# Kernel optimization log

Hardware: AMD Instinct MI355X
Metric: run time of the kernel (lower is better)

## Reference

```python
"""Hybrid chunk-causal streaming-encoder trunk (YOCO-style dual path).

Layers 0..N_A-1 use a multi-scale causal pooling mixer (PoolFormer style, four
channel groups with trailing windows 2/4/8/16, cumulative-sum form, minus the
token, per-group linear map, per-channel scale) widened Mamba-block style with a
SiLU gate path. After the last pooling layer, ONE shared K/V is projected from the
residual stream and reused by every later differential-attention layer
(Diff-Transformer: two softmax maps per head, difference weighted by a learned
lambda, per-head RMSNorm, (1 - lambda_init) scaling), again with a SiLU gate path.
Every layer is a single sub-layer with sandwich RMSNorm and adaLN shift/scale/gate
from the per-sequence conditioning vector c. Attention uses the block-causal chunk
mask (CHUNK frames per chunk) and no positional encoding.

Inputs:  x (BATCH, SEQ, D_MODEL) float32, c (BATCH, D_MODEL) float32, weights.
Output:  (BATCH, SEQ, D_MODEL).
"""
import math
import jax, jax.numpy as jnp
from jax import lax

D_MODEL = 1024
BATCH = 16
SEQ = 2048
DEPTH = 4

CHUNK = 64
Q_BLOCK = 128
N_A = DEPTH // 2
N_B = DEPTH - N_A
EXPAND_A = 2
E_A = EXPAND_A * D_MODEL
POOL_WINDOWS = (2, 4, 8, 16)
N_POOL_GROUPS = len(POOL_WINDOWS)
G_A = E_A // N_POOL_GROUPS
N_HEADS_B = D_MODEL // 128
HEAD_DIM_B = 64
V_DIM_B = 2 * HEAD_DIM_B
QK_B = N_HEADS_B * 2 * HEAD_DIM_B
E_B = N_HEADS_B * V_DIM_B
EPS = 1e-6
SUBLN_EPS = 1e-5


def lambda_init_fn(layer_idx):
    return 0.8 - 0.6 * math.exp(-0.3 * layer_idx)


def rms_norm(x, g, eps=EPS):
    xf = x.astype(jnp.float32)
    y = xf * lax.rsqrt(jnp.mean(xf * xf, axis=-1, keepdims=True) + eps)
    return (y * g.astype(jnp.float32)).astype(x.dtype)


def modulate(h, shift, scale):
    return h * (1.0 + scale[:, None, :]) + shift[:, None, :]


def pool_mixer(h, w_in, w_group, ch_scale, w_out):
    """Multi-scale trailing-window pooling mixer with SiLU gate path."""
    B, S, _ = h.shape
    u, z = jnp.split(h @ w_in, 2, axis=-1)
    uf = u.astype(jnp.float32).reshape(B, S, N_POOL_GROUPS, G_A)
    cs = jnp.cumsum(uf, axis=1)
    cs = jnp.concatenate([jnp.zeros_like(cs[:, :1]), cs], axis=1)
    t = jnp.arange(S)
    pooled = []
    for g, w in enumerate(POOL_WINDOWS):
        lo = jnp.maximum(t + 1 - w, 0)
        cnt = jnp.minimum(t + 1, w).astype(jnp.float32)
        win_sum = cs[:, 1:, g] - jnp.take(cs[:, :, g], lo, axis=1)
        pooled.append(win_sum / cnt[None, :, None])
    pooled = jnp.stack(pooled, axis=2) - uf
    mixed = jnp.einsum('bsgi,gio->bsgo', pooled.astype(u.dtype), w_group)
    mixed = mixed.reshape(B, S, E_A) * ch_scale
    return (mixed * jax.nn.silu(z)) @ w_out


def shared_kv(x, kv_norm, kv_shift, kv_scale, w_kv):
    B, S, _ = x.shape
    hk = modulate(rms_norm(x, kv_norm), kv_shift, kv_scale)
    kv = hk @ w_kv
    k = kv[..., :QK_B].reshape(B, S, N_HEADS_B, 2, HEAD_DIM_B)
    v = kv[..., QK_B:].reshape(B, S, N_HEADS_B, V_DIM_B)
    return k, v


def diff_attention(h, k, v, w_in, lam_vec, subln_g, w_out, lam_init):
    """Differential attention over the shared K/V with block-causal chunk mask."""
    B, S, _ = h.shape
    q, z = jnp.split(h @ w_in, 2, axis=-1)
    q = q.reshape(B, S, N_HEADS_B, 2, HEAD_DIM_B)
    lv = lam_vec.astype(jnp.float32)
    lam = jnp.exp(jnp.sum(lv[0] * lv[1])) - jnp.exp(jnp.sum(lv[2] * lv[3])) + lam_init
    n_blk = S // Q_BLOCK
    qb = q.reshape(B, n_blk, Q_BLOCK, N_HEADS_B, 2, HEAD_DIM_B).transpose(1, 0, 2, 3, 4, 5)
    key_chunk = jnp.arange(S) // CHUNK
    sm_scale = HEAD_DIM_B ** -0.5

    def block(args):
        q_i, i = args
        s = jnp.einsum('bqhcd,bkhcd->bhcqk', q_i, k).astype(jnp.float32) * sm_scale
        q_chunk = (i * Q_BLOCK + jnp.arange(Q_BLOCK)) // CHUNK
        mask = key_chunk[None, :] <= q_chunk[:, None]
        p = jax.nn.softmax(jnp.where(mask, s, -jnp.inf), axis=-1)
        a = p[:, :, 0] - lam * p[:, :, 1]
        return jnp.einsum('bhqk,bkhv->bqhv', a.astype(v.dtype), v)

    o = lax.map(block, (qb, jnp.arange(n_blk)))
    o = o.transpose(1, 0, 2, 3, 4).reshape(B, S, N_HEADS_B, V_DIM_B)
    o = rms_norm(o, subln_g, SUBLN_EPS) * (1.0 - lam_init)
    y = o.reshape(B, S, E_B) * jax.nn.silu(z)
    return y @ w_out


def setup_inputs(seed: int = 0) -> dict:
    key = jax.random.key(seed)
    ks = jax.random.split(key, 20)
    f32 = jnp.float32
    D = D_MODEL

    def nrm(k, shape, s):
        return jax.random.normal(k, shape, f32) * s

    return {
        "x": nrm(ks[0], (BATCH, SEQ, D), 1.0),
        "c": nrm(ks[1], (BATCH, D), 1.0),
        "ada_w": nrm(ks[2], (DEPTH, D, 3 * D), 0.5 * D ** -0.5),
        "ada_b": nrm(ks[3], (DEPTH, 3 * D), 0.02),
        "norm_pre": 1.0 + nrm(ks[4], (DEPTH, D), 0.05),
        "norm_post": 1.0 + nrm(ks[5], (DEPTH, D), 0.05),
        "a_w_in": nrm(ks[6], (N_A, D, 2 * E_A), D ** -0.5),
        "a_w_group": nrm(ks[7], (N_A, N_POOL_GROUPS, G_A, G_A), G_A ** -0.5),
        "a_scale": 1.0 + nrm(ks[8], (N_A, E_A), 0.1),
        "a_w_out": nrm(ks[9], (N_A, E_A, D), E_A ** -0.5),
        "kv_norm": 1.0 + nrm(ks[10], (D,), 0.05),
        "kv_ada_w": nrm(ks[11], (D, 2 * D), 0.5 * D ** -0.5),
        "kv_ada_b": nrm(ks[12], (2 * D,), 0.02),
        "w_kv": nrm(ks[13], (D, QK_B + E_B), D ** -0.5),
        "b_w_in": nrm(ks[14], (N_B, D, QK_B + E_B), D ** -0.5),
        "b_lambda": nrm(ks[15], (N_B, 4, HEAD_DIM_B), 0.1),
        "b_subln": 1.0 + nrm(ks[16], (N_B, V_DIM_B), 0.05),
        "b_w_out": nrm(ks[17], (N_B, E_B, D), E_B ** -0.5),
    }


def reference(x, c, ada_w, ada_b, norm_pre, norm_post, a_w_in, a_w_group, a_scale,
              a_w_out, kv_norm, kv_ada_w, kv_ada_b, w_kv, b_w_in, b_lambda, b_subln,
              b_w_out):
    cond = jax.nn.silu(c)
    k = v = None
    for l in range(DEPTH):
        shift, scale, gate = jnp.split(cond @ ada_w[l] + ada_b[l], 3, axis=-1)
        h = modulate(rms_norm(x, norm_pre[l]), shift, scale)
        if l < N_A:
            y = pool_mixer(h, a_w_in[l], a_w_group[l], a_scale[l], a_w_out[l])
        else:
            if l == N_A:
                kv_shift, kv_scale = jnp.split(cond @ kv_ada_w + kv_ada_b, 2, axis=-1)
                k, v = shared_kv(x, kv_norm, kv_shift, kv_scale, w_kv)
            j = l - N_A
            y = diff_attention(h, k, v, b_w_in[j], b_lambda[j], b_subln[j], b_w_out[j],
                               lambda_init_fn(l))
        x = x + gate[:, None, :] * rms_norm(y, norm_post[l])
    return x
```

## Files before the change

kernel.hip:

```cpp
#include <hip/hip_runtime.h>
#include <hip/hip_cooperative_groups.h>
#include <cstdio>
#include <cstdint>
#include <cmath>
namespace cg = cooperative_groups;

#define LAS __attribute__((address_space(3)))
typedef unsigned short bf16_t;
typedef short bf16x8 __attribute__((ext_vector_type(8)));
typedef short s16x4 __attribute__((ext_vector_type(4)));
typedef float f32x4 __attribute__((ext_vector_type(4)));
typedef float f32x16 __attribute__((ext_vector_type(16)));
typedef unsigned u32x4 __attribute__((ext_vector_type(4)));
typedef unsigned u32x2 __attribute__((ext_vector_type(2)));

constexpr int M = 32768, D = 1024, SEQ = 2048, NB = 16;
constexpr float EPS = 1e-6f, SUBLN_EPS = 1e-5f;
constexpr float C2 = 0.125f * 1.4426950408889634f;

constexpr size_t MiB = 1u << 20;
constexpr size_t WS_WA = 0;
constexpr size_t WS_WOUT = 16 * MiB;
constexpr size_t WS_WKV = 24 * MiB;
constexpr size_t WS_WBIN = 28 * MiB;
// ... 204 lines not shown
        const bf16_t* H5 = (const bf16_t*)(ws + WS_H5);
        const bf16_t* h = H5; const bf16_t* hk = H5 + (size_t)M * 1024;
        bf16_t* Kb = (bf16_t*)(ws + WS_H5 + 2 * SLOT); bf16_t* Vt = (bf16_t*)(ws + WS_H5 + 3 * SLOT); bf16_t* Qb = (bf16_t*)(ws + WS_H5 + 4 * SLOT);
        const bf16_t* Wkv = (const bf16_t*)(ws + WS_WKV);
        u.mode = 0; u.aux = nullptr; u.scale = 1.f; u.ldc = 1024; u.bjs = 128;
        if (L < 1024) {
            const int pm = (L >> 5) * 4 + (L & 3), pn = (L >> 2) & 7;
            u.A = (const char*)(h + (size_t)pm * 256 * 1024); u.B = (const char*)(Wbin + (size_t)pn * 256 * 1024);
            if (pn < 4) { u.O = Qb + (size_t)pm * 256 * 1024 + pn * 256; u.scale = C2; } else { u.O = Zbuf + (size_t)pm * 256 * 1024 + (pn - 4) * 256; }
        } else if (L < 1536) {
            L -= 1024; const int pm = (L >> 5) * 8 + (L & 7), pn = (L >> 3) & 3;
            u.A = (const char*)(hk + (size_t)pm * 256 * 1024); u.B = (const char*)(Wkv + (size_t)pn * 256 * 1024);
            u.O = Kb + ((size_t)((pm >> 3) * 8 + 2 * pn) * 2048 + (pm & 7) * 256) * 128; u.ldc = 128; u.bjs = 2048 * 128;
        } else {
            L -= 1536; const int pn = (L >> 5) * 8 + (L & 7), pm = (L >> 3) & 3;
            u.A = (const char*)(Wkv + (size_t)(1024 + pm * 256) * 1024); u.B = (const char*)(hk + (size_t)pn * 256 * 1024);
            u.O = Vt + ((size_t)((pn >> 3) * 8 + 2 * pm) * 128) * 2048 + (pn & 7) * 256; u.ldc = 2048;
        }
        return true;
    }
};

__device__ __forceinline__ void transpose_item(const float* W, int ldw, int K, bf16_t* WT, LAS float* scr, int kb, int nb, int lane) {
    const int k0 = 64 * kb, n0 = 32 * nb;
    float tv[32];
#pragma unroll
    for (int i = 0; i < 32; ++i) { const int kk = 2 * i + (lane >> 5); tv[i] = W[(size_t)(k0 + kk) * ldw + n0 + (lane & 31)]; }
#pragma unroll
    for (int i = 0; i < 32; ++i) { const int kk = 2 * i + (lane >> 5); scr[kk * 33 + (lane & 31)] = tv[i]; }
    asm volatile("s_waitcnt lgkmcnt(0)" ::: "memory");
    const int c = lane & 7;
#pragma unroll
    for (int j = 0; j < 4; ++j) { const int n = (lane >> 3) + 8 * j; const LAS float* s = scr + (8 * c) * 33 + n;
        u32x4 o; o.x = cvt_pk_bf16(s[0 * 33], s[1 * 33]); o.y = cvt_pk_bf16(s[2 * 33], s[3 * 33]); o.z = cvt_pk_bf16(s[4 * 33], s[5 * 33]); o.w = cvt_pk_bf16(s[6 * 33], s[7 * 33]);
        *(u32x4*)(WT + (size_t)(n0 + n) * K + k0 + 8 * c) = o; }
    asm volatile("s_waitcnt lgkmcnt(0)" ::: "memory");
}

__device__ __forceinline__ void phase_p0a(const Args& a, LAS unsigned char* lds, int G, int vcu, const bool do_gemv, const int it_lo, const int it_hi) {
    const int tid = threadIdx.x, lane = tid & 63, wave = __builtin_amdgcn_readfirstlane(tid >> 6);
    unsigned char* ws = a.ws;
    LAS float* cl = (LAS float*)lds;
    LAS float* red = (LAS float*)(lds + 65536);
    bool cl_ready = false;
    for (int T = vcu; T < (do_gemv ? 224 : 0); T += G) {
        if (!cl_ready) {
            for (int e = tid; e < 16 * 1024; e += 512) cl[e] = silu_f(a.in[1][e]);
            cl_ready = true;
        }
        __syncthreads();
        const int n0 = T * 64; const float* W; const float* bias; float* out; int ldw;
        if (n0 < 12288) { const int l = n0 / 3072, nn = n0 % 3072; W = a.in[2] + (size_t)l * 1024 * 3072 + nn; ldw = 3072; bias = a.in[3] + l * 3072 + nn; out = (float*)(ws + WS_ADA) + (size_t)l * 16 * 3072 + nn; }
        else { const int nn = n0 - 12288; W = a.in[11] + nn; ldw = 2048; bias = a.in[12] + nn; out = (float*)(ws + WS_KVADA) + nn; }
        float acc[16];
#pragma unroll
        for (int b = 0; b < 16; ++b) acc[b] = 0.f;
        const int kbeg = wave * 128;
#pragma unroll 2
        for (int k = kbeg; k < kbeg + 128; k += 4) {
            const float w0 = W[(size_t)(k + 0) * ldw + lane], w1 = W[(size_t)(k + 1) * ldw + lane], w2 = W[(size_t)(k + 2) * ldw + lane], w3 = W[(size_t)(k + 3) * ldw + lane];
#pragma unroll
            for (int b = 0; b < 16; ++b) { const f32x4 cv = *(const LAS f32x4*)(cl + b * 1024 + k); acc[b] += (cv.x * w0 + cv.y * w1) + (cv.z * w2 + cv.w * w3); }
        }
#pragma unroll
        for (int b = 0; b < 16; ++b) red[(wave * 16 + b) * 64 + lane] = acc[b];
        __syncthreads();
#pragma unroll
        for (int bb = 0; bb < 2; ++bb) { const int b = wave + 8 * bb; float s = bias[lane];
#pragma unroll
            for (int w = 0; w < 8; ++w) s += red[(w * 16 + b) * 64 + lane];
            out[(size_t)b * ldw + lane] = s; }
    }
    __syncthreads();
    LAS float* scr = (LAS float*)(lds + wave * 8448);
    const int gw = vcu * 8 + wave, NGW = G * 8;
    bf16_t* WA = (bf16_t*)(ws + WS_WA); bf16_t* WOUT = (bf16_t*)(ws + WS_WOUT); bf16_t* WKV = (bf16_t*)(ws + WS_WKV);
    bf16_t* WBIN = (bf16_t*)(ws + WS_WBIN); bf16_t* WBOUT = (bf16_t*)(ws + WS_WBOUT); bf16_t* WGT = (bf16_t*)(ws + WS_WGT); bf16_t* WU = (bf16_t*)(ws + WS_WU);
    for (int it = it_lo + gw; it < it_hi; it += NGW) {
        int r = it;
        if (r < 2048) { const int l = r >> 10; r &= 1023;
            transpose_item(a.in[6] + (size_t)l * 1024 * 4096 + 2048, 4096, 1024, WA + (size_t)l * 4096 * 1024 + (size_t)2048 * 1024, scr, r >> 6, r & 63, lane); continue; } r -= 2048;
        if (r < 2048) { const int l = r >> 10; r &= 1023;
            transpose_item(a.in[9] + (size_t)l * 2048 * 1024, 1024, 2048, WOUT + (size_t)l * 1024 * 2048, scr, r >> 5, r & 31, lane); continue; } r -= 2048;
        if (r < 1024) { transpose_item(a.in[13], 2048, 1024, WKV, scr, r >> 6, r & 63, lane); continue; } r -= 1024;
        if (r < 2048) { const int j = r >> 10; r &= 1023;
            transpose_item(a.in[14] + (size_t)j * 1024 * 2048, 2048, 1024, WBIN + (size_t)j * 2048 * 1024, scr, r >> 6, r & 63, lane); continue; } r -= 2048;
        if (r < 1024) { const int j = r >> 9; r &= 511;
            transpose_item(a.in[17] + (size_t)j * 1024 * 1024, 1024, 1024, WBOUT + (size_t)j * 1024 * 1024, scr, r >> 5, r & 31, lane); continue; } r -= 1024;
        if (r < 1024) { const int lg = r >> 7; r &= 127;
            transpose_item(a.in[7] + (size_t)lg * 512 * 512, 512, 512, WGT + (size_t)lg * 512 * 512, scr, r >> 4, r & 15, lane); continue; } r -= 1024;
        {
            const int l = r >> 10, k = r & 1023; const float* src = a.in[6] + ((size_t)l * 1024 + k) * 4096;
#pragma unroll
            for (int q = 0; q < 4; ++q) { const int col = q * 512 + lane * 8; const f32x4 v0 = *(const f32x4*)(src + col), v1 = *(const f32x4*)(src + col + 4);
                u32x4 o; o.x = cvt_pk_bf16(v0.x, v0.y); o.y = cvt_pk_bf16(v0.z, v0.w); o.z = cvt_pk_bf16(v1.x, v1.y); o.w = cvt_pk_bf16(v1.z, v1.w);
                *(u32x4*)(WU + ((size_t)(l * 4 + q) * 1024 + k) * 512 + lane * 8) = o; }
        }
    }
}

struct RowP { f32x4 gp[4], sc[4], sh[4]; };
__device__ __forceinline__ void load_rowp(RowP& P, const float* ada_prev  , const float* npost, const float* ada_next, const float* npre, int lane) {
#pragma unroll
    for (int j = 0; j < 4; ++j) {
        const int col = 4 * lane + 256 * j;
        if (ada_prev) P.gp[j] = *(const f32x4*)(ada_prev + 2048 + col) * *(const f32x4*)(npost + col); else P.gp[j] = (f32x4){0.f, 0.f, 0.f, 0.f};
        if (ada_next) { P.sc[j] = *(const f32x4*)(npre + col) * (*(const f32x4*)(ada_next + 1024 + col) + 1.0f); P.sh[j] = *(const f32x4*)(ada_next + col); }
        else { P.sc[j] = (f32x4){0.f, 0.f, 0.f, 0.f}; P.sh[j] = P.sc[j]; }
    }
}
struct RowIn { f32x4 x[4]; u32x2 y[4]; };
template <bool XBF = false>
__device__ __forceinline__ void row_load(RowIn& R, const void* xrow_, const bf16_t* yrow, int lane) {
    if (XBF) { const bf16_t* xrow = (const bf16_t*)xrow_;
#pragma unroll
        for (int j = 0; j < 4; ++j) { const u32x2 w = *(const u32x2*)(xrow + 4 * lane + 256 * j); R.x[j] = (f32x4){bf_lo(w.x), bf_hi(w.x), bf_lo(w.y), bf_hi(w.y)}; }
    } else { const float* xrow = (const float*)xrow_;
#pragma unroll
        for (int j = 0; j < 4; ++j) R.x[j] = *(const f32x4*)(xrow + 4 * lane + 256 * j); }
    if (yrow) {
#pragma unroll
        for (int j = 0; j < 4; ++j) R.y[j] = *(const u32x2*)(yrow + 4 * lane + 256 * j);
    }
}
__device__ __forceinline__ float row_compute(f32x4 (&xv)[4], const RowIn& R, bool has_y, const RowP& P) {
#pragma unroll
    for (int j = 0; j < 4; ++j) xv[j] = R.x[j];
    if (has_y) {
        f32x4 yv[4]; float s = 0.f;
#pragma unroll
        for (int j = 0; j < 4; ++j) { const u32x2 w = R.y[j]; yv[j] = (f32x4){bf_lo(w.x), bf_hi(w.x), bf_lo(w.y), bf_hi(w.y)};
            s += (yv[j].x * yv[j].x + yv[j].y * yv[j].y) + (yv[j].z * yv[j].z + yv[j].w * yv[j].w); }
        const float ry = __builtin_amdgcn_rsqf(wave_sum(s) * (1.f / 1024.f) + EPS);
#pragma unroll
        for (int j = 0; j < 4; ++j) xv[j] = xv[j] + P.gp[j] * (yv[j] * ry);
    }
    float s2 = 0.f;
#pragma unroll
    for (int j = 0; j < 4; ++j) s2 += (xv[j].x * xv[j].x + xv[j].y * xv[j].y) + (xv[j].z * xv[j].z + xv[j].w * xv[j].w);
    return __builtin_amdgcn_rsqf(wave_sum(s2) * (1.f / 1024.f) + EPS);
}
__device__ __forceinline__ float row_update(f32x4 (&xv)[4], const float* xrow, const bf16_t* yrow, const RowP& P, int lane) {
    RowIn R; row_load(R, xrow, yrow, lane); return row_compute(xv, R, yrow != nullptr, P);
}

template <bool XOB> __device__ __forceinline__ void phase_e_pool(const float* xold, const bf16_t* y, void* xnew_, const float* ada_prev_all  , const float* npost,
                                             const float* ada_next_all, const float* npre, bf16_t* H5, LAS unsigned char* lds, int G, int vcu) {
    const int tid = threadIdx.x, lane = tid & 63, wave = __builtin_amdgcn_readfirstlane(tid >> 6);
    LAS unsigned char* hbuf = lds;
    for (int T = vcu; T < M / 128; T += G) {
        const int m0 = T * 128, b = m0 / SEQ, t0 = m0 % SEQ;
        RowP P; load_rowp(P, ada_prev_all ? ada_prev_all + b * 3072 : nullptr, npost, ada_next_all + b * 3072, npre, lane);
        for (int c = 0; c < 9; ++c) {
            u32x2 xs[2][4];
#pragma unroll
            for (int rr = 0; rr < 2; ++rr) {
                const int r = wave * 2 + rr, t = t0 - 16 + 16 * c + r, m = m0 - 16 + 16 * c + r, slot = (16 * c + r) & 31;
                LAS unsigned char* hrow = hbuf + slot * 2048;
                if (t < 0) {
#pragma unroll
                    for (int j = 0; j < 4; ++j) { *(LAS u32x2*)(hrow + (4 * lane + 256 * j) * 2) = (u32x2){0u, 0u}; xs[rr][j] = (u32x2){0u, 0u}; }
                } else {
                    f32x4 xv[4]; const float rx = row_update(xv, xold + (size_t)m * D, y ? y + (size_t)m * D : nullptr, P, lane);
#pragma unroll
                    for (int j = 0; j < 4; ++j) { xs[rr][j] = (u32x2){cvt_pk_bf16(xv[j].x, xv[j].y), cvt_pk_bf16(xv[j].z, xv[j].w)};
                        const f32x4 h = xv[j] * rx * P.sc[j] + P.sh[j];
                        *(LAS u32x2*)(hrow + (4 * lane + 256 * j) * 2) = (u32x2){cvt_pk_bf16(h.x, h.y), cvt_pk_bf16(h.z, h.w)}; }
                }
            }
            if (XOB && y && c >= 1) { bf16_t* xnew = (bf16_t*)xnew_;
#pragma unroll
                for (int rr = 0; rr < 2; ++rr) { const size_t m = (size_t)m0 - 16 + 16 * c + wave * 2 + rr;
#pragma unroll
                    for (int j = 0; j < 4; ++j) *(u32x2*)(xnew + m * D + 4 * lane + 256 * j) = xs[rr][j]; }
            }
            __syncthreads();
            if (c >= 1) {
                const int half = tid >> 8, c4 = tid & 255;
                f32x4 hist[23];
#pragma unroll
                for (int i = 0; i < 23; ++i) { const int slot = (16 * c + 8 * half - 15 + i) & 31; const u32x2 w = *(const LAS u32x2*)(hbuf + slot * 2048 + c4 * 8);
                    hist[i] = (f32x4){bf_lo(w.x), bf_hi(w.x), bf_lo(w.y), bf_hi(w.y)}; }
#pragma unroll
                for (int j = 0; j < 8; ++j) {
                    const int rloc = 16 * (c - 1) + 8 * half + j, t = t0 + rloc; const size_t m = (size_t)m0 + rloc;
                    const f32x4 v0 = hist[j + 15];
                    f32x4 s2 = v0 + hist[j + 14];
                    f32x4 s4 = s2 + (hist[j + 13] + hist[j + 12]);
                    f32x4 s8 = s4 + ((hist[j + 11] + hist[j + 10]) + (hist[j + 9] + hist[j + 8]));
                    f32x4 s16 = s8 + (((hist[j + 7] + hist[j + 6]) + (hist[j + 5] + hist[j + 4])) + ((hist[j + 3] + hist[j + 2]) + (hist[j + 1] + hist[j + 0])));
                    const float i2 = 1.f / (float)min(t + 1, 2), i4 = 1.f / (float)min(t + 1, 4), i8 = 1.f / (float)min(t + 1, 8), i16 = 1.f / (float)min(t + 1, 16);
                    const f32x4 o2 = s2 * i2 - v0, o4 = s4 * i4 - v0, o8 = s8 * i8 - v0, o16 = s16 * i16 - v0;
                    bf16_t* dst = H5 + m * 1024 + c4 * 4;
                    *(u32x2*)(dst) = (u32x2){cvt_pk_bf16(v0.x, v0.y), cvt_pk_bf16(v0.z, v0.w)};
                    *(u32x2*)(dst + (size_t)1 * M * 1024) = (u32x2){cvt_pk_bf16(o2.x, o2.y), cvt_pk_bf16(o2.z, o2.w)};
                    *(u32x2*)(dst + (size_t)2 * M * 1024) = (u32x2){cvt_pk_bf16(o4.x, o4.y), cvt_pk_bf16(o4.z, o4.w)};
                    *(u32x2*)(dst + (size_t)3 * M * 1024) = (u32x2){cvt_pk_bf16(o8.x, o8.y), cvt_pk_bf16(o8.z, o8.w)};
                    *(u32x2*)(dst + (size_t)4 * M * 1024) = (u32x2){cvt_pk_bf16(o16.x, o16.y), cvt_pk_bf16(o16.z, o16.w)};
                }
            }
            __syncthreads();
        }
    }
}

template <bool XIB, bool XOB> __device__ __forceinline__ void phase_e_rows(const void* xold_, const bf16_t* y, void* xnew_, const float* ada_prev_all, const float* npost,
                                             const float* ada_next_all, const float* npre, bf16_t* hout,
                                             const float* kvada_all  , const float* kvnorm, bf16_t* hkout, int G, int vcu) {
    const int tid = threadIdx.x, lane = tid & 63, wave = __builtin_amdgcn_readfirstlane(tid >> 6);
    for (int grp = vcu * 8 + wave; grp < M / 16; grp += G * 8) {
        const int m0 = grp * 16, b = m0 / SEQ;
        RowP P; load_rowp(P, ada_prev_all + b * 3072, npost, ada_next_all ? ada_next_all + b * 3072 : nullptr, npre, lane);
        f32x4 ksc[4], ksh[4];
        if (kvada_all) {
#pragma unroll
            for (int j = 0; j < 4; ++j) { const int col = 4 * lane + 256 * j; ksc[j] = *(const f32x4*)(kvnorm + col) * (*(const f32x4*)(kvada_all + b * 2048 + 1024 + col) + 1.0f); ksh[j] = *(const f32x4*)(kvada_all + b * 2048 + col); }
        }
        const size_t xes = XIB ? 2 : 4;
        RowIn Rn; row_load<XIB>(Rn, (const char*)xold_ + (size_t)m0 * D * xes, y + (size_t)m0 * D, lane);
        for (int r = 0; r < 16; ++r) {
            const size_t m = (size_t)m0 + r;
            const RowIn Rc = Rn;
            if (r + 1 < 16) row_load<XIB>(Rn, (const char*)xold_ + (m + 1) * D * xes, y + (m + 1) * D, lane);
            f32x4 xv[4]; const float rx = row_compute(xv, Rc, true, P);
            if (XOB) { bf16_t* xnew = (bf16_t*)xnew_;
#pragma unroll
                for (int j = 0; j < 4; ++j) *(u32x2*)(xnew + m * D + 4 * lane + 256 * j) = (u32x2){cvt_pk_bf16(xv[j].x, xv[j].y), cvt_pk_bf16(xv[j].z, xv[j].w)};
            } else { float* xnew = (float*)xnew_;
#pragma unroll
                for (int j = 0; j < 4; ++j) *(f32x4*)(xnew + m * D + 4 * lane + 256 * j) = xv[j]; }
            if (ada_next_all) {
#pragma unroll
                for (int j = 0; j < 4; ++j) { const f32x4 h = xv[j] * rx * P.sc[j] + P.sh[j];
                    *(u32x2*)(hout + m * D + 4 * lane + 256 * j) = (u32x2){cvt_pk_bf16(h.x, h.y), cvt_pk_bf16(h.z, h.w)}; }
            }
            if (kvada_all) {
#pragma unroll
                for (int j = 0; j < 4; ++j) { const f32x4 h = xv[j] * rx * ksc[j] + ksh[j];
                    *(u32x2*)(hkout + m * D + 4 * lane + 256 * j) = (u32x2){cvt_pk_bf16(h.x, h.y), cvt_pk_bf16(h.z, h.w)}; }
            }
        }
    }
}

namespace att {
constexpr int KSTR = 144, VSTR = 144, K_BYTES = 64 * KSTR, V_OFF = 2 * K_BYTES, STAGE = V_OFF + 128 * VSTR;
constexpr int X_OFF = 0, Y_OFF = 65536, YSTR = 272;
__device__ __forceinline__ float max3f(float a, float b, float c) { return __builtin_fmaxf(__builtin_fmaxf(a, b), c); }
template <int VAR> __device__ __forceinline__ void attn_unit(int b, int hd, int qb, const bf16_t* QO, bf16_t* Ob, const bf16_t* Kb, const bf16_t* Vt, const bf16_t* Zb, const float* subln, float lam, float one_m_li, LAS unsigned char* lds) {
    const int tid = threadIdx.x, lane = tid & 63, l32 = lane & 31, hi = lane >> 5, wave = __builtin_amdgcn_readfirstlane(tid >> 6);
    const int mp = wave >> 2, qw = wave & 3;
    const size_t rowbase = (size_t)b * SEQ; const int q0 = qb * 128;
    const int NT = 2 * qb + 2, my_last = 2 * qb + (qw >> 1);
    const int srow = tid >> 3, sp = tid & 7, vrow = tid >> 2, vq = tid & 3;
    const bf16_t* kg = Kb + ((size_t)(b * 8 + hd) * 2048 + srow) * 128 + sp * 8;
    const bf16_t* vg = Vt + ((size_t)(b * 8 + hd) * 128 + vrow) * 2048 + vq * 16;
    const int kl = srow * KSTR + sp * 16, vl = V_OFF + vrow * VSTR + vq * 32;
    bf16x8 qf[4];
    { const bf16_t* qp = QO + (rowbase + q0 + 32 * qw + l32) * 1024 + hd * 128 + mp * 64 + hi * 8;
#pragma unroll
      for (int kk = 0; kk < 4; ++kk) qf[kk] = *(const bf16x8*)(qp + kk * 16); }
    u32x4 rk0, rk1, rv0, rv1;
#define STAGE_LOAD(t) do { const size_t ko = (size_t)(t) * 64 * 128, vo = (size_t)(t) * 64; \
        rk0 = *(const u32x4*)(kg + ko); rk1 = *(const u32x4*)(kg + ko + 64); rv0 = *(const u32x4*)(vg + vo); rv1 = *(const u32x4*)(vg + vo + 8); } while (0)
#define STAGE_STORE(stoff) do { LAS unsigned char* st_ = lds + (stoff); \
        *(LAS u32x4*)(st_ + kl) = rk0; *(LAS u32x4*)(st_ + K_BYTES + kl) = rk1; \
        *(LAS u32x4*)(st_ + vl) = (u32x4){rv0.x, rv0.y, rv1.x, rv1.y}; *(LAS u32x4*)(st_ + vl + 16) = (u32x4){rv0.z, rv0.w, rv1.z, rv1.w}; } while (0)
    STAGE_LOAD(0);
    STAGE_STORE(0);
    __syncthreads();
    f32x16 o[4];
#pragma unroll
    for (int i = 0; i < 4; ++i) o[i] = (f32x16){0.f, 0.f, 0.f, 0.f, 0.f, 0.f, 0.f, 0.f, 0.f, 0.f, 0.f, 0.f, 0.f, 0.f, 0.f, 0.f};
    f32x16 negm = (f32x16){0.f, 0.f, 0.f, 0.f, 0.f, 0.f, 0.f, 0.f, 0.f, 0.f, 0.f, 0.f, 0.f, 0.f, 0.f, 0.f};
    float mhat = 0.f, lsum = 0.f;
    u32x4 pw[4];
    pw[0] = pw[1] = pw[2] = pw[3] = (u32x4){0u, 0u, 0u, 0u};
    const int koff = mp * K_BYTES + l32 * KSTR + hi * 16, voff = V_OFF + l32 * VSTR + hi * 16;
#define LOADV(stoff, D0, D1) _Pragma("unroll") for (int dvb = D0; dvb < D1; ++dvb) _Pragma("unroll") for (int sj = 0; sj < 4; ++sj) \
        vf[(dvb & 1) * 4 + sj] = *(const LAS bf16x8*)(lds + (stoff) + voff + dvb * 32 * VSTR + sj * 32);
#define PVMMA(D0, D1) _Pragma("unroll") for (int dvb = D0; dvb < D1; ++dvb) _Pragma("unroll") for (int sj = 0; sj < 4; ++sj) \
        o[dvb] = __builtin_amdgcn_mfma_f32_32x32x16_bf16(vf[(dvb & 1) * 4 + sj], __builtin_bit_cast(bf16x8, pw[sj]), o[dvb], 0, 0, 0);
#define PV_ALL(stoff) do { { bf16x8 vf[8]; LOADV(stoff, 0, 2) PVMMA(0, 2) } { bf16x8 vf[8]; LOADV(stoff, 2, 4) PVMMA(2, 4) } } while (0)
#define EXPS(sX, J0) do { \
        _Pragma("unroll") for (int r = 0; r < 16; ++r) { sX[r] = __builtin_amdgcn_exp2f(sX[r]); ps += sX[r]; } \
        _Pragma("unroll") for (int j = 0; j < 2; ++j) \
            pn[J0 + j] = (u32x4){cvt_pk_bf16(sX[8 * j], sX[8 * j + 1]), cvt_pk_bf16(sX[8 * j + 2], sX[8 * j + 3]), cvt_pk_bf16(sX[8 * j + 4], sX[8 * j + 5]), cvt_pk_bf16(sX[8 * j + 6], sX[8 * j + 7])}; \
    } while (0)
#define BAR_LDS() asm volatile("s_waitcnt lgkmcnt(0)\n\ts_barrier" ::: "memory")
    int so_prev = 0, so_cur = 0, so_next = STAGE;
    for (int kt = 0; kt < NT; ++kt) {
        const bool more = (kt + 1 < NT);
        if (more && !(VAR & 1)) STAGE_LOAD(kt + 1);
        if (!(VAR & 2)) {
            {
                const bool act = (kt <= my_last);
                __builtin_amdgcn_s_setprio(2);
                bf16x8 kf[8];
#pragma unroll
                for (int kk = 0; kk < 4; ++kk) { kf[2 * kk] = *(const LAS bf16x8*)(lds + so_cur + koff + kk * 32); kf[2 * kk + 1] = *(const LAS bf16x8*)(lds + so_cur + koff + 32 * KSTR + kk * 32); }
                f32x16 s0 = __builtin_amdgcn_mfma_f32_32x32x16_bf16(kf[0], qf[0], negm, 0, 0, 0);
                f32x16 s1 = __builtin_amdgcn_mfma_f32_32x32x16_bf16(kf[1], qf[0], negm, 0, 0, 0);
#pragma unroll
                for (int kk = 1; kk < 4; ++kk) {
                    s0 = __builtin_amdgcn_mfma_f32_32x32x16_bf16(kf[2 * kk], qf[kk], s0, 0, 0, 0);
                    s1 = __builtin_amdgcn_mfma_f32_32x32x16_bf16(kf[2 * kk + 1], qf[kk], s1, 0, 0, 0);
                }
                float m0 = max3f(s0[0], s0[1], s0[2]), m1 = max3f(s0[8], s0[9], s0[10]), m2 = max3f(s1[0], s1[1], s1[2]), m3 = max3f(s1[8], s1[9], s1[10]);
                m0 = max3f(m0, s0[3], s0[4]); m1 = max3f(m1, s0[11], s0[12]); m2 = max3f(m2, s1[3], s1[4]); m3 = max3f(m3, s1[11], s1[12]);
                m0 = max3f(m0, s0[5], s0[6]); m1 = max3f(m1, s0[13], s0[14]); m2 = max3f(m2, s1[5], s1[6]); m3 = max3f(m3, s1[13], s1[14]);
                m0 = max3f(m0, s0[7], m1); m2 = max3f(m2, s1[7], m3);
                const float lm = max3f(m0, m2, fmaxf(s0[15], s1[15]));
                u32x4 pn[4]; float ps = 0.f, f = 1.0f;
                const bool rare = (kt == 0) || __any(act && lm > 8.0f);
                if (rare) {
                    const float mx = fmaxf(lm, __shfl_xor(lm, 32));
                    const float dl = (kt == 0) ? mx : fmaxf(mx, 0.f);
                    f = __builtin_amdgcn_exp2f(-dl); mhat += dl;
#pragma unroll
                    for (int r = 0; r < 16; ++r) { s0[r] -= dl; s1[r] -= dl; negm[r] = -mhat; }
                }
                __builtin_amdgcn_s_setprio(1);
#define PV_EXP_PATTERN() do { __builtin_amdgcn_sched_group_barrier(0x100, 2, 0); \
        _Pragma("unroll") for (int g_ = 0; g_ < 8; ++g_) { __builtin_amdgcn_sched_group_barrier(0x008, 1, 0); __builtin_amdgcn_sched_group_barrier(0x100, 1, 0); __builtin_amdgcn_sched_group_barrier(0x002, 5, 0); } } while (0)
                { bf16x8 vf[8]; LOADV(so_prev, 0, 2) PVMMA(0, 2) EXPS(s0, 0); asm volatile("" : "+v"(pn[0]), "+v"(pn[1]), "+v"(ps)); PV_EXP_PATTERN(); }
                __builtin_amdgcn_sched_barrier(0);
                { bf16x8 vf[8]; LOADV(so_prev, 2, 4) PVMMA(2, 4) EXPS(s1, 2); asm volatile("" : "+v"(pn[2]), "+v"(pn[3]), "+v"(ps)); PV_EXP_PATTERN(); }
                __builtin_amdgcn_sched_barrier(0);
#undef PV_EXP_PATTERN
                __builtin_amdgcn_s_setprio(0);
                if (rare && kt > 0) {
                    lsum *= f;
#pragma unroll
                    for (int i = 0; i < 4; ++i)
#pragma unroll
                        for (int r = 0; r < 16; ++r) o[i][r] *= f;
                }
                lsum += act ? ps : 0.f;
                const unsigned keep = act ? 0xffffffffu : 0u;
#pragma unroll
                for (int j = 0; j < 4; ++j) pw[j] = (u32x4){pn[j].x & keep, pn[j].y & keep, pn[j].z & keep, pn[j].w & keep};
            }
        }
        if (more && !(VAR & 1)) STAGE_STORE(so_next);
        BAR_LDS();
        so_prev = so_cur; so_cur = so_next; so_next = (so_next == 2 * STAGE) ? 0 : so_next + STAGE;
    }
    if (!(VAR & 2) && NT - 1 <= my_last) PV_ALL(so_prev);
#undef BAR_LDS
#undef EXPS
#undef PV_ALL
#undef STAGE_LOAD
#undef STAGE_STORE
#undef LOADV
#undef PVMMA
    const int fw = wave >> 1, fh = wave & 1, pc = lane & 15;
    u32x4 zpre[4];
#pragma unroll
    for (int i = 0; i < 4; ++i) { const int q = 16 * fh + 4 * i + (lane >> 4); zpre[i] = *(const u32x4*)(Zb + (rowbase + q0 + 32 * fw + q) * 1024 + hd * 128 + 8 * pc); }
    const f32x4 g0 = *(const f32x4*)(subln + 8 * pc), g1 = *(const f32x4*)(subln + 8 * pc + 4);
    __syncthreads();
    { const auto rr = __builtin_amdgcn_permlane32_swap(__float_as_uint(lsum), __float_as_uint(lsum), false, false); lsum = __uint_as_float(rr[0]) + __uint_as_float(rr[1]); }
    const float sc = (mp == 0 ? 1.0f : -lam) * __builtin_amdgcn_rcpf(lsum);
    LAS f32x4* xb = (LAS f32x4*)(lds + X_OFF) + qw * 1024 + lane;
    if (mp == 1) {
#pragma unroll
        for (int i = 0; i < 4; ++i)
#pragma unroll
            for (int rg = 0; rg < 4; ++rg) xb[(i * 4 + rg) * 64] = (f32x4){o[i][4 * rg] * sc, o[i][4 * rg + 1] * sc, o[i][4 * rg + 2] * sc, o[i][4 * rg + 3] * sc};
    }
    __syncthreads();
    if (mp == 0) {
        float ssq = 0.f;
#pragma unroll
        for (int i = 0; i < 4; ++i)
#pragma unroll
            for (int rg = 0; rg < 4; ++rg) { const f32x4 t = xb[(i * 4 + rg) * 64];
#pragma unroll
                for (int e = 0; e < 4; ++e) { const float v = o[i][4 * rg + e] * sc + t[e]; o[i][4 * rg + e] = v; ssq += v * v; } }
        { const auto rr = __builtin_amdgcn_permlane32_swap(__float_as_uint(ssq), __float_as_uint(ssq), false, false); ssq = __uint_as_float(rr[0]) + __uint_as_float(rr[1]); }
        const float rs = __builtin_amdgcn_rsqf(ssq * (1.f / 128.f) + SUBLN_EPS) * one_m_li;
        LAS unsigned char* yb = lds + Y_OFF + qw * (32 * YSTR);
#pragma unroll
        for (int i = 0; i < 4; ++i)
#pragma unroll
            for (int rg = 0; rg < 4; ++rg)
                *(LAS u32x2*)(yb + l32 * YSTR + (32 * i + 8 * rg + 4 * hi) * 2) = (u32x2){cvt_pk_bf16(o[i][4 * rg] * rs, o[i][4 * rg + 1] * rs), cvt_pk_bf16(o[i][4 * rg + 2] * rs, o[i][4 * rg + 3] * rs)};
    }
    __syncthreads();
    {
        const LAS unsigned char* yb = lds + Y_OFF + fw * (32 * YSTR);
#pragma unroll
        for (int i = 0; i < 4; ++i) {
            const int q = 16 * fh + 4 * i + (lane >> 4);
            const u32x4 yv = *(const LAS u32x4*)(yb + q * YSTR + pc * 16);
            const size_t off = (rowbase + q0 + 32 * fw + q) * 1024 + hd * 128 + 8 * pc;
            const u32x4 zv = zpre[i];
            u32x4 w;
            w.x = cvt_pk_bf16(bf_lo(yv.x) * g0.x * silu_f(bf_lo(zv.x)), bf_hi(yv.x) * g0.y * silu_f(bf_hi(zv.x)));
            w.y = cvt_pk_bf16(bf_lo(yv.y) * g0.z * silu_f(bf_lo(zv.y)), bf_hi(yv.y) * g0.w * silu_f(bf_hi(zv.y)));
            w.z = cvt_pk_bf16(bf_lo(yv.z) * g1.x * silu_f(bf_lo(zv.z)), bf_hi(yv.z) * g1.y * silu_f(bf_hi(zv.z)));
            w.w = cvt_pk_bf16(bf_lo(yv.w) * g1.z * silu_f(bf_lo(zv.w)), bf_hi(yv.w) * g1.w * silu_f(bf_hi(zv.w)));
            *(u32x4*)(Ob + off) = w;
        }
    }
    __syncthreads();
}
template <int VAR> __device__ __forceinline__ void attn_phase(unsigned char* ws, bf16_t* Ob, const bf16_t* Zb, const float* lamvec, const float* subln, float lam_init, LAS unsigned char* lds, int G, int vcu) {
    const int lane = threadIdx.x & 63;
    const float pa = wave_sum(lamvec[lane] * lamvec[64 + lane]), pb = wave_sum(lamvec[128 + lane] * lamvec[192 + lane]);
    const float lam = __expf(pa) - __expf(pb) + lam_init;
    const bf16_t* QO = (const bf16_t*)(ws + WS_H5 + 4 * SLOT); const bf16_t* Kb = (const bf16_t*)(ws + WS_H5 + 2 * SLOT); const bf16_t* Vt = (const bf16_t*)(ws + WS_H5 + 3 * SLOT);
    if (G == 256) {
        const int x = vcu >> 5, j = vcu & 31, g4 = j >> 3, p = j & 7;
        for (int i = 0; i < 8; ++i) { const int bh = x * 16 + (i >> 1) * 4 + g4; const int qb = (i & 1) ? p : 15 - p;
            attn_unit<VAR>(bh >> 3, bh & 7, qb, QO, Ob, Kb, Vt, Zb, subln, lam, 1.0f - lam_init, lds); }
    } else {
        for (int u = vcu; u < 2048; u += G) attn_unit<VAR>(u >> 7, (u >> 4) & 7, u & 15, QO, Ob, Kb, Vt, Zb, subln, lam, 1.0f - lam_init, lds);
    }
}
}


#define XB_TMO      128
#define XB_XCNT(j)  (256  + 64 * (j))
#define XB_XSUB(j)  (1280 + 64 * (j))
#define XB_XGEN(j)  (2304 + 64 * (j))
#define XB_TOP      3328
#define XB_TOPGEN   3392
#define XCD_BAR_WORDS 3456
#define XB_SPIN_CAP (1u << 18)
__device__ __forceinline__ unsigned xb_ld(unsigned* p)              { return __hip_atomic_load(p, __ATOMIC_RELAXED, __HIP_MEMORY_SCOPE_AGENT); }
__device__ __forceinline__ unsigned xb_add(unsigned* p, unsigned v) { return __hip_atomic_fetch_add(p, v, __ATOMIC_RELAXED, __HIP_MEMORY_SCOPE_AGENT); }
__device__ __forceinline__ unsigned xb_xcc_id() { return (unsigned)__builtin_amdgcn_s_getreg((3 << 11) | 20) & 0xFu; }
#define XB_SPIN(cond, bar) do { unsigned _sp = 0; while (cond) { __builtin_amdgcn_s_sleep(1); \
    if ((++_sp & 255u) == 0u) { if (xb_ld(&(bar)[XB_TMO])) break; if (_sp > XB_SPIN_CAP) { atomicAdd(&(bar)[XB_TMO], 1u); break; } } } } while (0)
struct XcdBarrier { unsigned* bar; unsigned x; volatile LAS unsigned* st; };
__device__ __forceinline__ XcdBarrier xcd_barrier_post(unsigned* bar, volatile LAS unsigned* st) {
    XcdBarrier b; b.bar = bar; b.x = xb_xcc_id(); b.st = st;
    if (threadIdx.x == 0) (void)xb_add(&bar[XB_XCNT(b.x)], 1u);
    return b;
}
__device__ __forceinline__ void xcd_barrier_complete(unsigned* bar, unsigned x, unsigned& nloc, unsigned& nx) {
    const unsigned G = gridDim.x * gridDim.y * gridDim.z;
    unsigned sum, cnt, mine, sp = 0u;
    for (;;) {
        sum = 0u; cnt = 0u; mine = 0u;
#pragma unroll
        for (unsigned j = 0; j < 16; ++j) { const unsigned c = xb_ld(&bar[XB_XCNT(j)]); sum += c; cnt += (c > 0u) ? 1u : 0u; mine = (j == x) ? c : mine; }
        if (sum == G) break;
        __builtin_amdgcn_s_sleep(1);
        if ((++sp & 255u) == 0u) { if (xb_ld(&bar[XB_TMO])) break; if (sp > XB_SPIN_CAP) { atomicAdd(&bar[XB_TMO], 1u); break; } }
    }
    nloc = mine > 0u ? mine : 1u; nx = cnt > 0u ? cnt : 1u;
}
__device__ __forceinline__ void xcd_barrier(const XcdBarrier& b) {
    asm volatile("s_waitcnt vmcnt(0)" ::: "memory");
    __syncthreads();
    if (threadIdx.x == 0) {
        unsigned* bar = b.bar;
        __builtin_amdgcn_s_waitcnt(0);
        unsigned nloc = b.st[0], nx = b.st[1];
        if (nloc == 0u) { xcd_barrier_complete(bar, b.x, nloc, nx); b.st[0] = nloc; b.st[1] = nx; }
        const unsigned old = xb_add(&bar[XB_XSUB(b.x)], 1u);
        const unsigned gen = old / nloc;
        if (old + 1u == (gen + 1u) * nloc) {
            __builtin_amdgcn_fence(__ATOMIC_RELEASE, "agent");
            asm volatile("s_waitcnt vmcnt(0)" ::: "memory");
            const unsigned og = xb_add(&bar[XB_TOP], 1u);
            const unsigned tg = og / nx;
            if (og + 1u == (tg + 1u) * nx) xb_add(&bar[XB_TOPGEN], 1u);
            else XB_SPIN(xb_ld(&bar[XB_TOPGEN]) == tg, bar);
            __builtin_amdgcn_fence(__ATOMIC_ACQUIRE, "agent");
            xb_add(&bar[XB_XGEN(b.x)], 1u);
            asm volatile("s_waitcnt vmcnt(0)" ::: "memory");
        } else {
            XB_SPIN(xb_ld(&bar[XB_XGEN(b.x)]) == gen, bar);
            __builtin_amdgcn_fence(__ATOMIC_ACQUIRE, "agent");
            asm volatile("s_waitcnt vmcnt(0)" ::: "memory");
        }
    }
    __syncthreads();
}

__global__ void __launch_bounds__(512) fwd_megakernel(Args a) {
    extern __shared__ __attribute__((aligned(16))) unsigned char lds_raw[];
    LAS unsigned char* lds = (LAS unsigned char*)lds_raw;
    cg::grid_group grid = cg::this_grid();
    const int G = gridDim.x, bx = blockIdx.x;
    const int vcu = (G % 8 == 0) ? (bx % 8) * (G / 8) + bx / 8 : bx;
    unsigned char* ws = a.ws;
    const int lo = a.ph_lo, hi = a.ph_hi;
    if (threadIdx.x < 64) ((LAS unsigned*)(lds + LDS_MISC))[threadIdx.x] = 0u;
    __syncthreads();
    XcdBarrier xbar = xcd_barrier_post((unsigned*)(ws + WS_CTL), (volatile LAS unsigned*)(lds + LDS_MISC));
    bf16_t* H5 = (bf16_t*)(ws + WS_H5);
    const float* ADA = (const float*)(ws + WS_ADA); const float* KVADA = (const float*)(ws + WS_KVADA);
    bf16_t* GW16 = (bf16_t*)(ws + WS_GW); float* GW32 = (float*)(ws + WS_GW);
    bf16_t* OUT16 = (bf16_t*)a.out;
#ifndef PROBE_VAR
#define PROBE9
#define PROBE13
#else
#define PROBE9 att::attn_phase<PROBE_VAR>(ws, OUT16 + (size_t)M * 1024, OUT16, a.in[15], a.in[16], a.lam_init[0], lds, G, vcu);
#define PROBE13 att::attn_phase<PROBE_VAR>(ws, OUT16 + (size_t)M * 1024, OUT16, a.in[15] + 256, a.in[16] + 128, a.lam_init[1], lds, G, vcu);
#endif
#define IN(k) (lo <= (k) && (k) < hi)
#define SEAM(k) do { if ((k) + 1 < hi) { if (hi > 1000) grid.sync(); else xcd_barrier(xbar); } } while (0)
    if (IN(0)) { phase_p0a(a, lds, G, vcu, true, 8192, 11264); SEAM(0); }
    if (IN(1)) {
        { SchedFold S{ws, G, vcu}; pg8::gemm_phase(lds, 512, S); }
        phase_p0a(a, lds, G, vcu, false, 0, 8192);
        __syncthreads();
        phase_e_pool<false>(a.in[0], nullptr, nullptr, nullptr, nullptr, ADA + 0 * 16 * 3072, a.in[4] + 0 * D, H5, lds, G, vcu);
        SEAM(1);
    }
    if (IN(2)) { SchedA1 S{ws, OUT16, a.in[8] + 0 * 2048, 0, G, vcu}; pg8::gemm_phase(lds, 1024, S); SEAM(2); }
    if (IN(3)) { SchedN1024 S{OUT16, (const bf16_t*)(ws + WS_WOUT), GW16, 2048, G, vcu}; pg8::gemm_phase(lds, 2048, S); SEAM(3); }
    if (IN(4)) { phase_e_pool<true>(a.in[0], GW16, a.out, ADA + 0 * 16 * 3072, a.in[5] + 0 * D, ADA + 1 * 16 * 3072, a.in[4] + 1 * D, H5, lds, G, vcu); SEAM(4); }
    if (IN(5)) { SchedA1 S{ws, GW16, a.in[8] + 1 * 2048, 1, G, vcu}; pg8::gemm_phase(lds, 1024, S); SEAM(5); }
    if (IN(6)) { SchedN1024 S{GW16, (const bf16_t*)(ws + WS_WOUT) + (size_t)1024 * 2048, H5 + (size_t)4 * M * 1024, 2048, G, vcu}; pg8::gemm_phase(lds, 2048, S); SEAM(6); }
    if (IN(7)) { phase_e_rows<true, true>(a.out, H5 + (size_t)4 * M * 1024, GW32, ADA + 1 * 16 * 3072, a.in[5] + 1 * D, ADA + 2 * 16 * 3072, a.in[4] + 2 * D, H5,
                              KVADA, a.in[10], H5 + (size_t)1 * M * 1024, G, vcu); SEAM(7); }
    if (IN(8)) { SchedB1 S{ws, (const bf16_t*)(ws + WS_WBIN), OUT16, 1, G, vcu}; pg8::gemm_phase(lds, 1024, S); SEAM(8); }
    if (IN(9)) { att::attn_phase<0>(ws, H5, OUT16, a.in[15], a.in[16], a.lam_init[0], lds, G, vcu); PROBE9 SEAM(9); }
    if (IN(10)) { SchedN1024 S{H5, (const bf16_t*)(ws + WS_WBOUT), OUT16 + (size_t)M * 1024, 1024, G, vcu}; pg8::gemm_phase(lds, 1024, S); SEAM(10); }
    if (IN(11)) { phase_e_rows<true, true>(GW32, OUT16 + (size_t)M * 1024, GW32, ADA + 2 * 16 * 3072, a.in[5] + 2 * D, ADA + 3 * 16 * 3072, a.in[4] + 3 * D, H5,
                               nullptr, nullptr, nullptr, G, vcu); SEAM(11); }
    if (IN(12)) { SchedB1 S{ws, (const bf16_t*)(ws + WS_WBIN) + (size_t)2048 * 1024, OUT16, 0, G, vcu}; pg8::gemm_phase(lds, 1024, S); SEAM(12); }
    if (IN(13)) { att::attn_phase<0>(ws, H5, OUT16, a.in[15] + 256, a.in[16] + 128, a.lam_init[1], lds, G, vcu); PROBE13 SEAM(13); }
    if (IN(14)) { SchedN1024 S{H5, (const bf16_t*)(ws + WS_WBOUT) + (size_t)1024 * 1024, H5 + (size_t)1 * M * 1024, 1024, G, vcu}; pg8::gemm_phase(lds, 1024, S); SEAM(14); }
    if (IN(15)) { phase_e_rows<true, false>(GW32, H5 + (size_t)1 * M * 1024, a.out, ADA + 3 * 16 * 3072, a.in[5] + 3 * D, nullptr, nullptr, nullptr,
                               nullptr, nullptr, nullptr, G, vcu); }
#undef IN
#undef SEAM
}

#ifndef MK_PER_PHASE
#define MK_PER_PHASE 0
#endif

extern "C" void kernel_launch(void* const* d_in, const int* in_sizes, int n_in, void* d_out, int out_size, void* d_ws, size_t ws_size, hipStream_t stream) {
    static int grid = 0;
    if (grid == 0) {
        if (n_in != 18 || out_size != M * D || ws_size < WS_END) { fprintf(stderr, "kernel_launch: unexpected shapes (n_in %d out %d ws %zu)\n", n_in, out_size, ws_size); grid = -1; return; }
        int dev = 0, cus = 0, per_cu = 0;
        (void)hipGetDevice(&dev);
        (void)hipDeviceGetAttribute(&cus, hipDeviceAttributeMultiprocessorCount, dev);
        (void)hipFuncSetAttribute((const void*)fwd_megakernel, hipFuncAttributeMaxDynamicSharedMemorySize, LDS_BYTES);
        (void)hipOccupancyMaxActiveBlocksPerMultiprocessor(&per_cu, (const void*)fwd_megakernel, 512, LDS_BYTES);
        if (per_cu < 1) { fprintf(stderr, "kernel_launch: occupancy query says %d blocks/CU\n", per_cu); grid = -1; return; }
        grid = cus;
    }
    if (grid < 0) return;
    Args a{};
    for (int i = 0; i < 18; ++i) a.in[i] = (const float*)d_in[i];
    a.out = (float*)d_out; a.ws = (unsigned char*)d_ws;
    a.lam_init[0] = (float)(0.8 - 0.6 * std::exp(-0.3 * 2.0)); a.lam_init[1] = (float)(0.8 - 0.6 * std::exp(-0.3 * 3.0));
#if MK_PER_PHASE
    for (int p = 0; p < 16; ++p) { a.ph_lo = p; a.ph_hi = p + 1; hipLaunchKernelGGL(fwd_megakernel, dim3(grid), dim3(512), LDS_BYTES, stream, a); }
#else
    a.ph_lo = 0; a.ph_hi = 16;
    (void)hipMemsetAsync((char*)d_ws + WS_CTL, 0, CTL_BYTES, stream);
    void* args[] = {&a};
    hipError_t e = hipLaunchCooperativeKernel((const void*)fwd_megakernel, dim3(grid), dim3(512), args, LDS_BYTES, stream);
    if (e != hipSuccess) fprintf(stderr, "cooperative launch failed: %s (grid %d)\n", hipGetErrorString(e), grid);
#endif
}
```

Baseline: 2.348 ms.

## Prefetch next attention unit's Q and first K/V tile during epilogue

The attention phase now loads the next work unit's Q fragments and first K/V stage into registers during the current unit's epilogue, before the final barrier. This hides global-load latency at the start of each unit. The pooling phase also writes the updated residual row right after computing it instead of holding it in a register array until after the loop. That lowers register pressure, and when XOB is off it adds an fp32 residual store path. Carrying the prefetch state across units raises register use in the attention unit and may reduce occupancy.

```diff
diff --git a/kernel.hip b/kernel.hip
--- a/kernel.hip
+++ b/kernel.hip
@@ -380,27 +380,27 @@
         const int m0 = T * 128, b = m0 / SEQ, t0 = m0 % SEQ;
         RowP P; load_rowp(P, ada_prev_all ? ada_prev_all + b * 3072 : nullptr, npost, ada_next_all + b * 3072, npre, lane);
         for (int c = 0; c < 9; ++c) {
-            u32x2 xs[2][4];
 #pragma unroll
             for (int rr = 0; rr < 2; ++rr) {
                 const int r = wave * 2 + rr, t = t0 - 16 + 16 * c + r, m = m0 - 16 + 16 * c + r, slot = (16 * c + r) & 31;
                 LAS unsigned char* hrow = hbuf + slot * 2048;
                 if (t < 0) {
 #pragma unroll
-                    for (int j = 0; j < 4; ++j) { *(LAS u32x2*)(hrow + (4 * lane + 256 * j) * 2) = (u32x2){0u, 0u}; xs[rr][j] = (u32x2){0u, 0u}; }
+                    for (int j = 0; j < 4; ++j) *(LAS u32x2*)(hrow + (4 * lane + 256 * j) * 2) = (u32x2){0u, 0u};
                 } else {
                     f32x4 xv[4]; const float rx = row_update(xv, xold + (size_t)m * D, y ? y + (size_t)m * D : nullptr, P, lane);
-#pragma unroll
-                    for (int j = 0; j < 4; ++j) { xs[rr][j] = (u32x2){cvt_pk_bf16(xv[j].x, xv[j].y), cvt_pk_bf16(xv[j].z, xv[j].w)};
-                        const f32x4 h = xv[j] * rx * P.sc[j] + P.sh[j];
+                    if (y && c >= 1) {
+                        if (XOB) { bf16_t* xnew = (bf16_t*)xnew_;
+#pragma unroll
+                            for (int j = 0; j < 4; ++j) *(u32x2*)(xnew + (size_t)m * D + 4 * lane + 256 * j) = (u32x2){cvt_pk_bf16(xv[j].x, xv[j].y), cvt_pk_bf16(xv[j].z, xv[j].w)};
+                        } else { float* xnew = (float*)xnew_;
+#pragma unroll
+                            for (int j = 0; j < 4; ++j) *(f32x4*)(xnew + (size_t)m * D + 4 * lane + 256 * j) = xv[j]; }
+                    }
+#pragma unroll
+                    for (int j = 0; j < 4; ++j) { const f32x4 h = xv[j] * rx * P.sc[j] + P.sh[j];
                         *(LAS u32x2*)(hrow + (4 * lane + 256 * j) * 2) = (u32x2){cvt_pk_bf16(h.x, h.y), cvt_pk_bf16(h.z, h.w)}; }
                 }
-            }
-            if (XOB && y && c >= 1) { bf16_t* xnew = (bf16_t*)xnew_;
-#pragma unroll
-                for (int rr = 0; rr < 2; ++rr) { const size_t m = (size_t)m0 - 16 + 16 * c + wave * 2 + rr;
-#pragma unroll
-                    for (int j = 0; j < 4; ++j) *(u32x2*)(xnew + m * D + 4 * lane + 256 * j) = xs[rr][j]; }
             }
             __syncthreads();
             if (c >= 1) {
@@ -475,7 +475,19 @@
 constexpr int KSTR = 144, VSTR = 144, K_BYTES = 64 * KSTR, V_OFF = 2 * K_BYTES, STAGE = V_OFF + 128 * VSTR;
 constexpr int X_OFF = 0, Y_OFF = 65536, YSTR = 272;
 __device__ __forceinline__ float max3f(float a, float b, float c) { return __builtin_fmaxf(__builtin_fmaxf(a, b), c); }
-template <int VAR> __device__ __forceinline__ void attn_unit(int b, int hd, int qb, const bf16_t* QO, bf16_t* Ob, const bf16_t* Kb, const bf16_t* Vt, const bf16_t* Zb, const float* subln, float lam, float one_m_li, LAS unsigned char* lds) {
+struct Pref { u32x4 rk0, rk1, rv0, rv1; bf16x8 qf[4]; };
+__device__ __forceinline__ void attn_prefetch(Pref& pf, int b, int hd, int qb, const bf16_t* QO, const bf16_t* Kb, const bf16_t* Vt) {
+    const int tid = threadIdx.x, lane = tid & 63, l32 = lane & 31, hi = lane >> 5, wave = __builtin_amdgcn_readfirstlane(tid >> 6);
+    const int mp = wave >> 2, qw = wave & 3;
+    const int srow = tid >> 3, sp = tid & 7, vrow = tid >> 2, vq = tid & 3;
+    const bf16_t* kg = Kb + ((size_t)(b * 8 + hd) * 2048 + srow) * 128 + sp * 8;
+    const bf16_t* vg = Vt + ((size_t)(b * 8 + hd) * 128 + vrow) * 2048 + vq * 16;
+    pf.rk0 = *(const u32x4*)(kg); pf.rk1 = *(const u32x4*)(kg + 64); pf.rv0 = *(const u32x4*)(vg); pf.rv1 = *(const u32x4*)(vg + 8);
+    const bf16_t* qp = QO + ((size_t)b * SEQ + qb * 128 + 32 * qw + l32) * 1024 + hd * 128 + mp * 64 + hi * 8;
+#pragma unroll
+    for (int kk = 0; kk < 4; ++kk) pf.qf[kk] = *(const bf16x8*)(qp + kk * 16);
+}
+template <int VAR> __device__ __forceinline__ void attn_unit(Pref& pf, bool has_next, int nb, int nhd, int nqb, int b, int hd, int qb, const bf16_t* QO, bf16_t* Ob, const bf16_t* Kb, const bf16_t* Vt, const bf16_t* Zb, const float* subln, float lam, float one_m_li, LAS unsigned char* lds) {
     const int tid = threadIdx.x, lane = tid & 63, l32 = lane & 31, hi = lane >> 5, wave = __builtin_amdgcn_readfirstlane(tid >> 6);
     const int mp = wave >> 2, qw = wave & 3;
     const size_t rowbase = (size_t)b * SEQ; const int q0 = qb * 128;
@@ -485,16 +497,14 @@
     const bf16_t* vg = Vt + ((size_t)(b * 8 + hd) * 128 + vrow) * 2048 + vq * 16;
     const int kl = srow * KSTR + sp * 16, vl = V_OFF + vrow * VSTR + vq * 32;
     bf16x8 qf[4];
-    { const bf16_t* qp = QO + (rowbase + q0 + 32 * qw + l32) * 1024 + hd * 128 + mp * 64 + hi * 8;
-#pragma unroll
-      for (int kk = 0; kk < 4; ++kk) qf[kk] = *(const bf16x8*)(qp + kk * 16); }
-    u32x4 rk0, rk1, rv0, rv1;
+#pragma unroll
+    for (int kk = 0; kk < 4; ++kk) qf[kk] = pf.qf[kk];
+    u32x4 rk0 = pf.rk0, rk1 = pf.rk1, rv0 = pf.rv0, rv1 = pf.rv1;
 #define STAGE_LOAD(t) do { const size_t ko = (size_t)(t) * 64 * 128, vo = (size_t)(t) * 64; \
         rk0 = *(const u32x4*)(kg + ko); rk1 = *(const u32x4*)(kg + ko + 64); rv0 = *(const u32x4*)(vg + vo); rv1 = *(const u32x4*)(vg + vo + 8); } while (0)
 #define STAGE_STORE(stoff) do { LAS unsigned char* st_ = lds + (stoff); \
         *(LAS u32x4*)(st_ + kl) = rk0; *(LAS u32x4*)(st_ + K_BYTES + kl) = rk1; \
         *(LAS u32x4*)(st_ + vl) = (u32x4){rv0.x, rv0.y, rv1.x, rv1.y}; *(LAS u32x4*)(st_ + vl + 16) = (u32x4){rv0.z, rv0.w, rv1.z, rv1.w}; } while (0)
-    STAGE_LOAD(0);
     STAGE_STORE(0);
     __syncthreads();
     f32x16 o[4];
@@ -587,6 +597,7 @@
 #pragma unroll
     for (int i = 0; i < 4; ++i) { const int q = 16 * fh + 4 * i + (lane >> 4); zpre[i] = *(const u32x4*)(Zb + (rowbase + q0 + 32 * fw + q) * 1024 + hd * 128 + 8 * pc); }
     const f32x4 g0 = *(const f32x4*)(subln + 8 * pc), g1 = *(const f32x4*)(subln + 8 * pc + 4);
+    if (has_next) attn_prefetch(pf, nb, nhd, nqb, QO, Kb, Vt);
     __syncthreads();
     { const auto rr = __builtin_amdgcn_permlane32_swap(__float_as_uint(lsum), __float_as_uint(lsum), false, false); lsum = __uint_as_float(rr[0]) + __uint_as_float(rr[1]); }
     const float sc = (mp == 0 ? 1.0f : -lam) * __builtin_amdgcn_rcpf(lsum);
@@ -641,10 +652,17 @@
     const bf16_t* QO = (const bf16_t*)(ws + WS_H5 + 4 * SLOT); const bf16_t* Kb = (const bf16_t*)(ws + WS_H5 + 2 * SLOT); const bf16_t* Vt = (const bf16_t*)(ws + WS_H5 + 3 * SLOT);
     if (G == 256) {
         const int x = vcu >> 5, j = vcu & 31, g4 = j >> 3, p = j & 7;
-        for (int i = 0; i < 8; ++i) { const int bh = x * 16 + (i >> 1) * 4 + g4; const int qb = (i & 1) ? p : 15 - p;
-            attn_unit<VAR>(bh >> 3, bh & 7, qb, QO, Ob, Kb, Vt, Zb, subln, lam, 1.0f - lam_init, lds); }
+#define UBH(i) (x * 16 + ((i) >> 1) * 4 + g4)
+#define UQB(i) (((i) & 1) ? p : 15 - p)
+        Pref pf; attn_prefetch(pf, UBH(0) >> 3, UBH(0) & 7, UQB(0), QO, Kb, Vt);
+        for (int i = 0; i < 8; ++i) { const int bh = UBH(i), qb = UQB(i), nbh = UBH(i + 1), nqb = UQB(i + 1);
+            attn_unit<VAR>(pf, i + 1 < 8, nbh >> 3, nbh & 7, nqb, bh >> 3, bh & 7, qb, QO, Ob, Kb, Vt, Zb, subln, lam, 1.0f - lam_init, lds); }
+#undef UBH
+#undef UQB
     } else {
-        for (int u = vcu; u < 2048; u += G) attn_unit<VAR>(u >> 7, (u >> 4) & 7, u & 15, QO, Ob, Kb, Vt, Zb, subln, lam, 1.0f - lam_init, lds);
+        Pref pf; if (vcu < 2048) attn_prefetch(pf, vcu >> 7, (vcu >> 4) & 7, vcu & 15, QO, Kb, Vt);
+        for (int u = vcu; u < 2048; u += G) { const int nu = u + G;
+            attn_unit<VAR>(pf, nu < 2048, nu >> 7, (nu >> 4) & 7, nu & 15, u >> 7, (u >> 4) & 7, u & 15, QO, Ob, Kb, Vt, Zb, subln, lam, 1.0f - lam_init, lds); }
     }
 }
 }
```

New measurement: 2.319 ms, median of 2. Within noise of the previous version (-1.2%).
